# Kernel tuning notes

Hardware: AMD Instinct MI355X
Metric: run time of the kernel (lower is better)

The kernel has to match this reference:

```python
"""Hybrid decoder block: parallel sliding-window GQA-with-sinks and gated linear attention (GLA)
branches merged by per-channel sigmoid gates, followed by a SwiGLU FFN.

Inputs:  x (BATCH, SEQ, D_MODEL) float32, plus per-layer parameters stacked on a leading DEPTH axis.
Output:  (BATCH, SEQ, D_MODEL) float32.

Per layer:
  u = RMSNorm(h)
  [aq|ak|av|gq|gk|gv|g_lr|g_r|gate_a|gate_b] = u @ W_in      (single combined input projection)
  A = SWA-GQA(aq, ak, av; window 128, per-head sinks, NoPE)  -> D_MODEL wide
  G = GLA(gq, gk, gv, low-rank forget gate) -> per-head RMSNorm -> * silu(g_r) -> D_MODEL wide
  h = h + (sigmoid(gate_a) * A + sigmoid(gate_b) * G) @ W_out
  h = h + SwiGLU(RMSNorm(h))
final RMSNorm.
"""
import jax, jax.numpy as jnp
from jax import lax

D_MODEL = 2048
BATCH = 8
SEQ = 2048
DEPTH = 1

HEAD_DIM = 64
N_Q_HEADS = D_MODEL // HEAD_DIM
N_KV_HEADS = 4
GQA_GROUP = N_Q_HEADS // N_KV_HEADS
WINDOW = 128

GLA_HEADS = 4
GLA_DK = (D_MODEL // 2) // GLA_HEADS
GLA_DV = D_MODEL // GLA_HEADS
GLA_GATE_RANK = 16
GLA_GATE_NORMALIZER = 16.0
GLA_CHUNK = 64

FFN_HIDDEN = ((8 * D_MODEL // 3 + 255) // 256) * 256

RMS_EPS = 1e-6
MASK_VALUE = -1e30

IN_WIDTHS = (
    N_Q_HEADS * HEAD_DIM,
    N_KV_HEADS * HEAD_DIM,
    N_KV_HEADS * HEAD_DIM,
    GLA_HEADS * GLA_DK,
    GLA_HEADS * GLA_DK,
    GLA_HEADS * GLA_DV,
    GLA_GATE_RANK,
    GLA_HEADS * GLA_DV,
    D_MODEL,
    D_MODEL,
)
D_IN = sum(IN_WIDTHS)


def _rmsnorm(x, w):
    xf = x.astype(jnp.float32)
    y = xf * lax.rsqrt(jnp.mean(xf * xf, axis=-1, keepdims=True) + RMS_EPS)
    return (y * w.astype(jnp.float32)).astype(x.dtype)


def _split_offsets():
    offs, acc = [], 0
    for w in IN_WIDTHS[:-1]:
        acc += w
        offs.append(acc)
    return offs


def _swa_sink_attention(q, k, v, sinks):
    """Causal sliding-window GQA with learned per-head sink logits, banded 128-query blocks.
    q: (B,T,HQ*HD); k,v: (B,T,HKV*HD); sinks: (HQ,). Returns (B,T,HQ*HD)."""
    B, T = q.shape[0], q.shape[1]
    nb = T // WINDOW
    qb = q.reshape(B, nb, WINDOW, N_KV_HEADS, GQA_GROUP, HEAD_DIM)
    kb = k.reshape(B, nb, WINDOW, N_KV_HEADS, HEAD_DIM)
    vb = v.reshape(B, nb, WINDOW, N_KV_HEADS, HEAD_DIM)
    k_prev = jnp.concatenate([jnp.zeros_like(kb[:, :1]), kb[:, :-1]], axis=1)
    v_prev = jnp.concatenate([jnp.zeros_like(vb[:, :1]), vb[:, :-1]], axis=1)
    kk = jnp.concatenate([k_prev, kb], axis=2)
    vv = jnp.concatenate([v_prev, vb], axis=2)
    s = jnp.einsum('bnqhgd,bnkhd->bhgnqk', qb, kk).astype(jnp.float32) * (HEAD_DIM ** -0.5)
    qi = jnp.arange(WINDOW)[:, None]
    ki = jnp.arange(2 * WINDOW)[None, :]
    rel = qi + WINDOW - ki
    band = (rel >= 0) & (rel < WINDOW)
    blk = jnp.arange(nb)[:, None, None]
    mask = band[None] & ((blk > 0) | (ki[None] >= WINDOW))
    s = jnp.where(mask, s, MASK_VALUE)
    sink = sinks.astype(jnp.float32).reshape(N_KV_HEADS, GQA_GROUP)[None, :, :, None, None, None]
    sink = jnp.broadcast_to(sink, s.shape[:-1] + (1,))
    p = jax.nn.softmax(jnp.concatenate([s, sink], axis=-1), axis=-1)[..., :-1]
    o = jnp.einsum('bhgnqk,bnkhd->bnqhgd', p.astype(vv.dtype), vv)
    return o.reshape(B, T, N_Q_HEADS * HEAD_DIM)


def _gla(q, k, v, log_a):
    """Chunked gated linear attention.
    S_t = diag(alpha_t) S_{t-1} + k_t^T v_t ; o_t = q_t S_t / sqrt(dk).
    q,k,log_a: (B,T,H,DK); v: (B,T,H,DV). Returns (B,T,H,DV) float32."""
    B, T = q.shape[0], q.shape[1]
    nc = T // GLA_CHUNK

    def chunk(t, d):
        return t.astype(jnp.float32).reshape(B, nc, GLA_CHUNK, GLA_HEADS, d).transpose(0, 3, 1, 2, 4)

    qc = chunk(q, GLA_DK) * (GLA_DK ** -0.5)
    kc = chunk(k, GLA_DK)
    vc = chunk(v, GLA_DV)
    g = jnp.cumsum(chunk(log_a, GLA_DK), axis=3)
    g_last = g[..., -1:, :]
    q_dec = qc * jnp.exp(g)
    k_inv = kc * jnp.exp(-g)
    k_to_end = kc * jnp.exp(g_last - g)
    causal = jnp.tril(jnp.ones((GLA_CHUNK, GLA_CHUNK), dtype=bool))
    att = jnp.where(causal, jnp.einsum('bhnid,bhnjd->bhnij', q_dec, k_inv), 0.0)
    o_intra = jnp.einsum('bhnij,bhnjv->bhniv', att, vc)
    upd = jnp.einsum('bhnjd,bhnjv->bhndv', k_to_end, vc)
    decay = jnp.exp(g_last[..., 0, :])

    def step(state, inp):
        d_c, u_c = inp
        return d_c[..., None] * state + u_c, state

    s0 = jnp.zeros((B, GLA_HEADS, GLA_DK, GLA_DV), jnp.float32)
    _, s_prev = lax.scan(step, s0, (jnp.moveaxis(decay, 2, 0), jnp.moveaxis(upd, 2, 0)))
    s_prev = jnp.moveaxis(s_prev, 0, 2)
    o_inter = jnp.einsum('bhnid,bhndv->bhniv', q_dec, s_prev)
    o = o_intra + o_inter
    return o.transpose(0, 2, 3, 1, 4).reshape(B, T, GLA_HEADS, GLA_DV)


def setup_inputs(seed: int = 0) -> dict:
    key = jax.random.key(seed)
    ks = jax.random.split(key, 14)
    f32 = jnp.float32

    def normal(k, shape, scale):
        return jax.random.normal(k, shape, f32) * scale

    return {
        "x": jax.random.normal(ks[0], (BATCH, SEQ, D_MODEL), f32),
        "norm1_w": 1.0 + normal(ks[1], (DEPTH, D_MODEL), 0.02),
        "w_in": normal(ks[2], (DEPTH, D_MODEL, D_IN), D_MODEL ** -0.5),
        "gla_gate_w2": normal(ks[3], (DEPTH, GLA_GATE_RANK, GLA_HEADS * GLA_DK), GLA_GATE_RANK ** -0.5),
        "gla_gate_b": normal(ks[4], (DEPTH, GLA_HEADS * GLA_DK), 0.02),
        "attn_sinks": normal(ks[5], (DEPTH, N_Q_HEADS), 0.5),
        "gla_norm_w": 1.0 + normal(ks[6], (DEPTH, GLA_DV), 0.02),
        "w_out": normal(ks[7], (DEPTH, D_MODEL, D_MODEL), D_MODEL ** -0.5),
        "norm2_w": 1.0 + normal(ks[8], (DEPTH, D_MODEL), 0.02),
        "w_ffn_gate": normal(ks[9], (DEPTH, D_MODEL, FFN_HIDDEN), D_MODEL ** -0.5),
        "w_ffn_up": normal(ks[10], (DEPTH, D_MODEL, FFN_HIDDEN), D_MODEL ** -0.5),
        "w_ffn_down": normal(ks[11], (DEPTH, FFN_HIDDEN, D_MODEL), FFN_HIDDEN ** -0.5),
        "final_norm_w": 1.0 + normal(ks[12], (D_MODEL,), 0.02),
    }


def reference(x, norm1_w, w_in, gla_gate_w2, gla_gate_b, attn_sinks, gla_norm_w, w_out,
              norm2_w, w_ffn_gate, w_ffn_up, w_ffn_down, final_norm_w):
    B, T, _ = x.shape
    offs = _split_offsets()
    h = x
    for l in range(DEPTH):
        u = _rmsnorm(h, norm1_w[l])
        proj = u @ w_in[l]
        aq, ak, av, gq, gk, gv, g_lr, g_r, gate_a, gate_b = jnp.split(proj, offs, axis=-1)

        attn_o = _swa_sink_attention(aq, ak, av, attn_sinks[l])

        gate_logit = (g_lr @ gla_gate_w2[l] + gla_gate_b[l]).astype(jnp.float32)
        log_a = jax.nn.log_sigmoid(gate_logit) / GLA_GATE_NORMALIZER
        gla_o = _gla(gq.reshape(B, T, GLA_HEADS, GLA_DK),
                     gk.reshape(B, T, GLA_HEADS, GLA_DK),
                     gv.reshape(B, T, GLA_HEADS, GLA_DV),
                     log_a.reshape(B, T, GLA_HEADS, GLA_DK))
        gla_o = _rmsnorm(gla_o, gla_norm_w[l]).astype(x.dtype)
        gla_o = gla_o.reshape(B, T, GLA_HEADS * GLA_DV) * jax.nn.silu(g_r)

        merged = jax.nn.sigmoid(gate_a) * attn_o + jax.nn.sigmoid(gate_b) * gla_o
        h = h + merged @ w_out[l]

        v2 = _rmsnorm(h, norm2_w[l])
        ff = jax.nn.silu(v2 @ w_ffn_gate[l]) * (v2 @ w_ffn_up[l])
        h = h + ff @ w_ffn_down[l]
    return _rmsnorm(h, final_norm_w)
```

## Files before the change

### kernel.hip

```cpp
#include <hip/hip_runtime.h>
#include <cstdio>
#include <cstdint>

#ifndef MK_N_LAUNCHES
#define MK_N_LAUNCHES 1
#endif

namespace pg8 {
#define PG8_LAS __attribute__((address_space(3)))
typedef unsigned short bf16_t;
typedef short bf16x8 __attribute__((ext_vector_type(8)));
typedef float f32x4 __attribute__((ext_vector_type(4)));
typedef unsigned u32x4 __attribute__((ext_vector_type(4)));
constexpr int BM = 256, BK = 64, HALF = 128, HTB = HALF * BK * 2  , STAGE_BYTES = 8 * HTB, NXCD = 8, WGM = 8;

__host__ __device__ __forceinline__ int lds_byte(int r, int c) { const int st = (r >> 4) * 2 + (c >> 5), rr = r & 15, cc = c & 31, ob = rr * 64 + cc * 2; return st * 1024 + (ob ^ (((ob >> 9) & 1) << 5)); }
__host__ __device__ __forceinline__ void stage_rc(int b, int& R, int& C) { const int st = b / 1024, sb = b % 1024, swz = sb ^ (((sb >> 9) & 1) << 5); R = (st >> 1) * 16 + swz / 64; C = (st & 1) * 32 + (swz % 64) / 2; }
__host__ __device__ __forceinline__ int perm32(int rho) { const int n = rho >> 4, i = rho & 15; return 8 * (i >> 2) + 4 * n + (i & 3); }

struct Unit { int pm, pn; };
struct Gemm { const bf16_t* A; const bf16_t* Bt; int M, N, K; };

struct StaticOrder {
    int nM, nN, nwg, G, c;
    __host__ __device__ void init(int M, int N, int G_, int c_) { nM = M / BM; nN = N / BM; nwg = nM * nN; G = G_; c = c_; }
    __host__ __device__ bool next(int i, Unit& u) const {
        const long L = (long)i * G + c; if (L >= nwg) return false;
        int wgid = (int)L; { const int q = nwg / NXCD, r = nwg % NXCD, xcd = wgid % NXCD, off = wgid / NXCD; wgid = (xcd < r ? xcd * (q + 1) : r * (q + 1) + (xcd - r) * q) + off; }
        const int nig = WGM * nN, gid = wgid / nig, fm = gid * WGM, gsz = (nM - fm) < WGM ? (nM - fm) : WGM;
        u.pm = fm + ((wgid % nig) % gsz); u.pn = (wgid % nig) / gsz; return true;
    }
    __device__ __forceinline__ void a_ready(const Unit&) const {}
    __device__ __forceinline__ void done(const Unit&) const {}
};

__device__ __forceinline__ unsigned cvt_pk_bf16(float lo, float hi) { unsigned r; asm volatile("v_cvt_pk_bf16_f32 %0, %1, %2" : "=v"(r) : "v"(lo), "v"(hi)); return r; }
__device__ __forceinline__ float sum4(const f32x4 v) { return (v[0] + v[1]) + (v[2] + v[3]); }
__device__ __forceinline__ float sq4(const f32x4 v) { return (v[0] * v[0] + v[1] * v[1]) + (v[2] * v[2] + v[3] * v[3]); }
constexpr float RMS_EPS = 1e-6f;

struct EpiProj {
    static constexpr bool PERM = true, AFTER_DRAIN = false;
    bf16_t* O; int ldc; const float* rstd; float* glr; int glr_tile;
// ... 145 lines not shown
            PG8_LDA(At, 0, 1); PG8_STAGE(PG8_SA(0, 0), a2, voffA);
            PG8_BAR; PG8_WAIT_L(0); PG8_MMA(1, 0, At, B0); PG8_BAR; PG8_SCHED;
            PG8_STAGE(PG8_SB(0, 1), b2 + hstep, voffB);
            PG8_WAIT_V(6); PG8_BAR; PG8_MMA(1, 1, At, B1); PG8_BAR;
            PG8_LDB(B0, 1, 0); PG8_SCHED; PG8_LDA(At, 1, 0); PG8_STAGE(PG8_SA(0, 1), a2 + hstep, voffA);
            PG8_WAIT_L(8); PG8_BAR; PG8_WAIT_L(0); PG8_MMA(0, 0, At, B0); PG8_BAR; PG8_SCHED;
            PG8_LDB(B1, 1, 1); PG8_STAGE(PG8_SB(1, 0), b3, voffB);
            PG8_BAR; PG8_WAIT_L(0); PG8_MMA(0, 1, At, B1); PG8_BAR;
            PG8_LDA(At, 1, 1); PG8_STAGE(PG8_SA(1, 0), a3, voffA);
            PG8_BAR; PG8_WAIT_L(0); PG8_MMA(1, 0, At, B0); PG8_BAR; PG8_SCHED;
            PG8_STAGE(PG8_SB(1, 1), b3 + hstep, voffB);
            PG8_WAIT_V(6); PG8_BAR; PG8_MMA(1, 1, At, B1); PG8_BAR;
            }
        }
        if constexpr (ALIGN_EPI) { if (wr == 0) PG8_BAR; }
        if constexpr (!Epi::AFTER_DRAIN) { E(acc, cur, wr, wc, fr, fq); S.done(cur); }
        if (!has_next) break;
#pragma unroll
        for (int a = 0; a < 2; ++a)
#pragma unroll
            for (int b = 0; b < 2; ++b)
#pragma unroll
                for (int m = 0; m < 4; ++m)
#pragma unroll
                    for (int n = 0; n < 2; ++n) acc[a][b][m][n] = (f32x4){0.f, 0.f, 0.f, 0.f};
        cur = nxt; cA = nA; cB = nB; ++ui;
        if constexpr (ALIGN_EPI) { if (wr == 1) PG8_BAR; }
    }
    PG8_WAIT_V(0);
    if constexpr (!ALIGN_EPI) { if (wr == 0) PG8_BAR; }
    PG8_BAR;
// ... 37 lines not shown
constexpr size_t WS_GLR = 2 * MiB;
constexpr size_t WS_DEC = 3 * MiB;
constexpr size_t WS_SSQG = 4 * MiB;
constexpr size_t WS_SSQ2 = 6 * MiB;
constexpr size_t WS_SSQ3 = 8 * MiB;
constexpr size_t WS_WOUT = 10 * MiB;
constexpr size_t WS_WDOWN = 18 * MiB;
constexpr size_t WS_WIN = 40 * MiB;
constexpr size_t WS_PROJ = 92 * MiB;
constexpr size_t WS_H1 = WS_PROJ;
constexpr size_t WS_H1B = WS_PROJ + 128 * MiB;
constexpr size_t WS_FF = WS_PROJ + 192 * MiB;
constexpr size_t WS_END = 492 * MiB;
static_assert(WS_WIN + (size_t)NP1 * D * 2 <= WS_PROJ && WS_PROJ + (size_t)M * PW * 2 <= WS_END && WS_FF + (size_t)M * FF * 2 <= WS_END && WS_WDOWN + (size_t)D * FF * 2 <= WS_WIN, "ws map");
constexpr size_t OUT_XB = 0;
constexpr size_t OUT_WGU = 64 * MiB;
constexpr int CW_BAR = 1024;

constexpr int RING_BYTES = 131072, LDSCTL_OFF = RING_BYTES, MISC_OFF = LDSCTL_OFF + 320, LDS_BYTES = 147456;

#define GAS __attribute__((address_space(1)))
#define LAS __attribute__((address_space(3)))
typedef unsigned short bf16;
typedef unsigned v4u __attribute__((ext_vector_type(4)));
typedef unsigned v2u __attribute__((ext_vector_type(2)));
typedef float f32x4 __attribute__((ext_vector_type(4)));
typedef GAS unsigned gu32;
#define LDS_WAIT() asm volatile("s_waitcnt lgkmcnt(0)" ::: "memory")
#define VM_WAIT() asm volatile("s_waitcnt vmcnt(0)" ::: "memory")
__device__ __forceinline__ unsigned f2bf(float f) { unsigned u = __builtin_bit_cast(unsigned, f); return (u + 0x7fffu + ((u >> 16) & 1u)) >> 16; }
// ... 66 lines not shown
        }
    }
    __syncthreads();
}

struct Frame {
    LAS unsigned char* lds;
    volatile LAS unsigned* MISC;
    gu32* ctl;
    int tid, lane, wave, vcu, G;
    const float *x, *norm1_w, *w_in, *gate_w2, *gate_b, *sinks, *gnorm_w, *w_out, *norm2_w, *w_gate, *w_up, *w_down, *fnorm_w;
    float* out;
    unsigned char* ws;
    bf16 *Win_t, *Wout_t, *Wgu_t, *Wdown_t, *XB, *PROJ, *MERGED, *H1B, *FFB;
    float *RSTD1, *GLR, *DEC, *SSQG, *SSQ2, *SSQ3, *H1;
};

__device__ __forceinline__ float wave_sum(float v) {
#pragma unroll
    for (int o = 1; o < 64; o <<= 1) v += __shfl_xor(v, o);
    return v;
}

__device__ __forceinline__ void p0_transpose_item(const float* W, int ldw, int srccol, const float* kscale, int K, bf16* WTrow0, LAS float* scr, int k0, int lane) {
#pragma unroll 8
    for (int i = 0; i < 32; ++i) { const int kk = 2 * i + (lane >> 5); float v = 0.f;
        if (srccol >= 0) v = W[(size_t)(k0 + kk) * ldw + srccol];
        if (kscale) v *= kscale[k0 + kk];
        scr[kk * 33 + (lane & 31)] = v; }
    LDS_WAIT(); asm volatile("" ::: "memory");
    const int c = lane & 7;
#pragma unroll
    for (int j = 0; j < 4; ++j) { const int n = (lane >> 3) + 8 * j; const LAS float* s = scr + (8 * c) * 33 + n;
        v4u o; o.x = pk2(s[0 * 33], s[1 * 33]); o.y = pk2(s[2 * 33], s[3 * 33]); o.z = pk2(s[4 * 33], s[5 * 33]); o.w = pk2(s[6 * 33], s[7 * 33]);
        *(GAS v4u*)(WTrow0 + (size_t)n * K + k0 + 8 * c) = o; }
    LDS_WAIT(); asm volatile("" ::: "memory");
}
__device__ __forceinline__ void p0_prologue(Frame& F) {
    LAS float* scr = (LAS float*)(F.lds + F.wave * 16384);
    const int gw = F.vcu * NWAVES + F.wave, NGW = F.G * NWAVES;
    constexpr int I_IN = (D / 64) * (NP1 / 32), I_OUT = (D / 64) * (D / 32), I_GU = (D / 64) * (2 * FF / 32), I_DN = (FF / 64) * (D / 32);
    constexpr int NITEMS = I_IN + I_OUT + I_GU + I_DN;
    const int l31 = F.lane & 31;
    for (int it = gw; it < NITEMS; it += NGW) {
        int r = it;
        if (r < I_IN) { const int nblk = NP1 / 32, kb = r / nblk, nb = r % nblk, n = nb * 32 + l31;
            const int sc = n < SRC_GLR ? n : (n < PW ? n + GRANK : (n < PW + GRANK ? SRC_GLR + (n - PW) : -1));
            p0_transpose_item(F.w_in, DIN, sc, F.norm1_w, D, F.Win_t + (size_t)(nb * 32) * D, scr, kb * 64, F.lane); continue; }
        r -= I_IN;
        if (r < I_OUT) { const int nblk = D / 32, kb = r / nblk, nb = r % nblk;
            p0_transpose_item(F.w_out, D, nb * 32 + l31, nullptr, D, F.Wout_t + (size_t)(nb * 32) * D, scr, kb * 64, F.lane); continue; }
        r -= I_OUT;
        if (r < I_GU) { const int nblk = 2 * FF / 32, kb = r / nblk, nb = r % nblk, n0 = nb * 32, pn = n0 >> 8, bj = (n0 >> 7) & 1, hl = (n0 & 127) + l31;
            p0_transpose_item(bj ? F.w_up : F.w_gate, FF, pn * 128 + hl, F.norm2_w, D, F.Wgu_t + (size_t)n0 * D, scr, kb * 64, F.lane); continue; }
        r -= I_GU;
        { const int nblk = D / 32, kb = r / nblk, nb = r % nblk;
            p0_transpose_item(F.w_down, D, nb * 32 + l31, nullptr, FF, F.Wdown_t + (size_t)(nb * 32) * FF, scr, kb * 64, F.lane); }
    }
    for (int m = gw; m < M; m += NGW) {
        const GAS f32x4* xr = (const GAS f32x4*)(F.x + (size_t)m * D) + F.lane;
        f32x4 v[8]; float s = 0.f;
#pragma unroll
        for (int j = 0; j < 8; ++j) { v[j] = xr[64 * j]; s += (v[j].x * v[j].x + v[j].y * v[j].y) + (v[j].z * v[j].z + v[j].w * v[j].w); }
        s = wave_sum(s);
        if (F.lane == 0) F.RSTD1[m] = 1.0f / sqrtf(s * (1.0f / D) + RMS_EPS);
        GAS v2u* o8 = (GAS v2u*)(F.XB + (size_t)m * D) + F.lane;
#pragma unroll
        for (int j = 0; j < 8; ++j) { v2u w; w.x = pk2(v[j].x, v[j].y); w.y = pk2(v[j].z, v[j].w); o8[64 * j] = w; }
    }
}

__device__ __forceinline__ void p2_gla_naive(Frame& F) {
    float* al = (float*)(F.lds);
    float* kk = al + 256;
    float* qq = kk + 256;
    float* vv = qq + 256;
    float* red = vv + 64;
    const int tid = F.tid, lane = F.lane, wave = F.wave;
    const int vl = tid >> 3, dq = tid & 7;
    for (int unit = blockIdx.x; unit < BATCH * GH * 8; unit += gridDim.x) {
        const int b = unit >> 5, h = (unit >> 3) & 3, vs = unit & 7;
        float S[32];
#pragma unroll
// ... 88 lines not shown
            for (int d2 = 0; d2 < 32; ++d2) {
                const unsigned wa = *(const unsigned*)(prow + C_GA + cb + 2 * d2), wb = *(const unsigned*)(prow + C_GB + cb + 2 * d2);
                const unsigned wr_ = *(const unsigned*)(prow + C_GR + cb + 2 * d2), wg = *(const unsigned*)(prow + C_GV + cb + 2 * d2);
                const float gr0 = bflo(wr_), gr1 = bfhi(wr_);
                const float gl0 = bflo(wg) * rg * F.gnorm_w[g * HD + 2 * d2] * (gr0 * sigmoidf_(gr0));
                const float gl1 = bfhi(wg) * rg * F.gnorm_w[g * HD + 2 * d2 + 1] * (gr1 * sigmoidf_(gr1));
                const float m0 = sigmoidf_(bflo(wa)) * (o[2 * d2] * il) + sigmoidf_(bflo(wb)) * gl0;
                const float m1 = sigmoidf_(bfhi(wa)) * (o[2 * d2 + 1] * il) + sigmoidf_(bfhi(wb)) * gl1;
                *(unsigned*)(mrow + 2 * d2) = pk2(m0, m1);
            }
        }
    }
    __syncthreads();
}

typedef short bf16x8_t __attribute__((ext_vector_type(8)));
typedef short s16x4_t __attribute__((ext_vector_type(4)));
typedef float f32x16 __attribute__((ext_vector_type(16)));
__device__ __forceinline__ unsigned cvtpk(float lo, float hi) { typedef float f2 __attribute__((ext_vector_type(2))); typedef __bf16 b2 __attribute__((ext_vector_type(2)));
    f2 v = {lo, hi}; b2 b = __builtin_convertvector(v, b2); return __builtin_bit_cast(unsigned, b); }
__device__ __forceinline__ s16x4_t tr_read(LAS const unsigned char* p) { return __builtin_bit_cast(s16x4_t, __builtin_amdgcn_ds_read_tr16_b64_v4i16((LAS s16x4_t*)p)); }
__device__ __forceinline__ bf16x8_t cat8(s16x4_t lo, s16x4_t hi) { return __builtin_shufflevector(lo, hi, 0, 1, 2, 3, 4, 5, 6, 7); }
#define MFMA16(a, b, c) __builtin_amdgcn_mfma_f32_16x16x32_bf16((a), (b), (c), 0, 0, 0)
#define MFMA32(a, b, c) __builtin_amdgcn_mfma_f32_32x32x16_bf16((a), (b), (c), 0, 0, 0)

__device__ __forceinline__ void p2a_gla_prep(Frame& F) {
    LAS float* glr_s = (LAS float*)F.lds;
    LAS float* tot = glr_s + 64 * 16;
    const int tid = F.tid, cp = tid & 127, tg = tid >> 7, d0 = 2 * cp;
    for (int unit = F.vcu; unit < BATCH * 32 * GH; unit += F.G) {
        const int b = unit >> 7, c = (unit >> 2) & 31, h = unit & 3;
        const size_t row0 = (size_t)b * SEQ + c * GCHUNK;
        __syncthreads();
        if (tid < 256) ((LAS f32x4*)glr_s)[tid] = ((const f32x4*)(F.GLR + row0 * 16))[tid];
        float wa[16], wb[16];
#pragma unroll
        for (int r = 0; r < 16; ++r) { const float2 w = *(const float2*)(F.gate_w2 + r * (GH * GDK) + h * GDK + d0); wa[r] = w.x; wb[r] = w.y; }
        const float2 bb = *(const float2*)(F.gate_b + h * GDK + d0);
        __syncthreads();
        float ga[16], gb[16]; float ca = 0.f, cb = 0.f;
// ... 30 lines not shown
__device__ __forceinline__ void p2b_gla_main(Frame& F) {
    constexpr int QST = 528, VST = 144, AST = 144, OST = 272;
    constexpr int L_QD = 0, L_KI = 64 * QST, L_V = 2 * 64 * QST, L_ATT = L_V + 64 * VST, L_OP = L_ATT + 64 * AST, L_DEC = L_OP + 2 * 64 * OST, L_END = L_DEC + 1024;
    static_assert(L_END <= RING_BYTES, "gla lds");
    LAS unsigned char* lds = F.lds;
    const int tid = F.tid, lane = F.lane, w = F.wave, cw = w & 3, kh = w >> 2, c16 = lane & 15, g = lane >> 4, q4 = (lane & 15) >> 2, p4 = lane & 3;
    for (int i = tid; i < 64 * AST / 4; i += NTHREADS) ((LAS unsigned*)(lds + L_ATT))[i] = 0u;
    for (int unit = F.vcu; unit < BATCH * GH * 8; unit += F.G) {
        const int b = unit >> 5, h = (unit >> 3) & 3, vs = unit & 7;
        f32x4 S[8];
#pragma unroll
        for (int t = 0; t < 8; ++t) S[t] = (f32x4){0.f, 0.f, 0.f, 0.f};
        v4u pq[4], pk[4], pv; float pdec = 0.f;
        const bf16* gq0 = F.PROJ + (size_t)b * SEQ * PW + C_GQ + h * GDK;
        const bf16* gk0 = F.PROJ + (size_t)b * SEQ * PW + C_GK + h * GDK;
        bf16* gv0 = F.PROJ + (size_t)b * SEQ * PW + C_GV + h * GDV + vs * 64;
        const float* dec0 = F.DEC + (size_t)b * 32 * (GH * GDK) + h * GDK;
#define GLA_LOAD(c) do { const size_t r0_ = (size_t)(c) * GCHUNK; \
        _Pragma("unroll") for (int i_ = 0; i_ < 4; ++i_) { const int id_ = tid + NTHREADS * i_, row_ = id_ >> 5, ch_ = id_ & 31; \
            pq[i_] = *(const v4u*)(gq0 + (r0_ + row_) * PW + ch_ * 8); pk[i_] = *(const v4u*)(gk0 + (r0_ + row_) * PW + ch_ * 8); } \
        pv = *(const v4u*)(gv0 + (r0_ + (tid >> 3)) * PW + (tid & 7) * 8); \
        if (tid < 256) pdec = dec0[(size_t)(c) * (GH * GDK) + tid]; } while (0)
#define GLA_STORE() do { \
        _Pragma("unroll") for (int i_ = 0; i_ < 4; ++i_) { const int id_ = tid + NTHREADS * i_, row_ = id_ >> 5, ch_ = id_ & 31; \
            *(LAS v4u*)(lds + L_QD + row_ * QST + ch_ * 16) = pq[i_]; *(LAS v4u*)(lds + L_KI + row_ * QST + ch_ * 16) = pk[i_]; } \
        *(LAS v4u*)(lds + L_V + (tid >> 3) * VST + (tid & 7) * 16) = pv; \
        if (tid < 256) *(LAS float*)(lds + L_DEC + tid * 4) = pdec; } while (0)
        __syncthreads();
        GLA_LOAD(0); GLA_STORE();
        __syncthreads();
        for (int c = 0; c < SEQ / GCHUNK; ++c) {
// ... 28 lines not shown
                for (int r = 0; r < 4; ++r) *(LAS float*)(lds + L_OP + kh * 64 * OST + (16 * it + 4 * g + r) * OST + (16 * cw + c16) * 4) = oa[r];
            }
#pragma unroll
            for (int t = 0; t < 8; ++t) {
#pragma unroll
                for (int s = 0; s < 2; ++s) { const LAS unsigned char* kp = lds + L_KI + (32 * s + 8 * g + q4) * QST + (128 * kh + 16 * t + 4 * p4) * 2; S[t] = MFMA16(cat8(tr_read(kp), tr_read(kp + 4 * QST)), vf[s], S[t]); }
                const f32x4 dc = *(const LAS f32x4*)(lds + L_DEC + (128 * kh + 16 * t + 4 * g) * 4);
                S[t] = S[t] * dc;
            }
            __syncthreads();
            { const int row = tid >> 3, cg = tid & 7;
                const LAS f32x4* o0 = (const LAS f32x4*)(lds + L_OP + row * OST + cg * 32); const LAS f32x4* o1 = (const LAS f32x4*)(lds + L_OP + 64 * OST + row * OST + cg * 32);
                const f32x4 a = o0[0] + o1[0], bq = o0[1] + o1[1];
                v4u wv; wv.x = cvtpk(a[0], a[1]); wv.y = cvtpk(a[2], a[3]); wv.z = cvtpk(bq[0], bq[1]); wv.w = cvtpk(bq[2], bq[3]);
                const size_t grow = (size_t)c * GCHUNK + row;
                *(v4u*)(gv0 + grow * PW + cg * 8) = wv;
                float ss = (a[0] * a[0] + a[1] * a[1]) + (a[2] * a[2] + a[3] * a[3]) + (bq[0] * bq[0] + bq[1] * bq[1]) + (bq[2] * bq[2] + bq[3] * bq[3]);
                ss += __shfl_xor(ss, 1); ss += __shfl_xor(ss, 2); ss += __shfl_xor(ss, 4);
                if (cg == 0) F.SSQG[((size_t)b * SEQ + grow) * 32 + h * 8 + vs] = ss; }
            if (c + 1 < SEQ / GCHUNK) GLA_STORE();
            __syncthreads();
        }
#undef GLA_LOAD
#undef GLA_STORE
    }
}

__device__ __forceinline__ int crow(int r, int hi) { return (r & 3) + 8 * (r >> 2) + 4 * hi; }
__device__ __forceinline__ void p3_attn(Frame& F) {
    constexpr int KST = 144, VST = 192;
    constexpr int L_K = 0, L_V = 256 * KST, L_OST = L_V + 256 * VST, L_WSF = L_OST + 8 * 4096, L_END = L_WSF + 8 * 128;
// ... 1 lines not shown
    LAS unsigned char* lds = F.lds;
    const int tid = F.tid, lane = F.lane, w = F.wave, r32 = lane & 31, hi = lane >> 5, q4 = (lane & 15) >> 2, p4 = lane & 3, blk = (lane >> 4) & 1;
    constexpr float C2 = 0.125f * 1.4426950408889634f, LOG2E = 1.4426950408889634f, NEG = -1e30f;
    LAS unsigned char* ost = lds + L_OST + w * 4096;
    LAS float* wsf = (LAS float*)(lds + L_WSF + w * 128);
    for (int unit = F.vcu; unit < BATCH * 16 * NKVH; unit += F.G) {
        const int b = unit >> 6, nb = (unit >> 2) & 15, kvh = unit & 3;
        __syncthreads();
#pragma unroll
        for (int i = 0; i < 4; ++i) { const int id = tid + NTHREADS * i, row = id >> 3, ch = id & 7; const int tok = (nb - 1) * WIN + row;
            v4u kv = {0u, 0u, 0u, 0u}, vv = {0u, 0u, 0u, 0u};
            if (tok >= 0) { const bf16* prow = F.PROJ + ((size_t)b * SEQ + tok) * PW + kvh * HD + ch * 8; kv = *(const v4u*)(prow + C_AK); vv = *(const v4u*)(prow + C_AV); }
            *(LAS v4u*)(lds + L_K + row * KST + ch * 16) = kv; *(LAS v4u*)(lds + L_V + row * VST + ch * 16) = vv; }
        __syncthreads();
        const int hq = kvh * GQA + w;
        const float sink2 = F.sinks[hq] * LOG2E;
        float gw8[8];
        { const f32x4 g0 = *(const f32x4*)(F.gnorm_w + w * HD + (lane & 7) * 8), g1 = *(const f32x4*)(F.gnorm_w + w * HD + (lane & 7) * 8 + 4);
            gw8[0] = g0[0]; gw8[1] = g0[1]; gw8[2] = g0[2]; gw8[3] = g0[3]; gw8[4] = g1[0]; gw8[5] = g1[1]; gw8[6] = g1[2]; gw8[7] = g1[3]; }
        for (int qt = 0; qt < 4; ++qt) {
            const size_t rowq = (size_t)b * SEQ + nb * WIN + 32 * qt;
            bf16x8_t qf[4];
#pragma unroll
            for (int s = 0; s < 4; ++s) qf[s] = *(const bf16x8_t*)(F.PROJ + (rowq + r32) * PW + C_AQ + hq * HD + 16 * s + 8 * hi);
            const int kt_lo = (nb == 0 && qt < 4) ? 4 - qt : 0;
            f32x16 sc[5];
#pragma unroll
            for (int k5 = 0; k5 < 5; ++k5) {
#pragma unroll
                for (int r = 0; r < 16; ++r) sc[k5][r] = NEG;
// ... 34 lines not shown
                    }
                }
            }
            lsum += __shfl_xor(lsum, 32);
            lsum += __builtin_amdgcn_exp2f(sink2 - mx);
            if (hi == 0) wsf[r32] = 1.0f / lsum;
#pragma unroll
            for (int r = 0; r < 16; ++r) { const int qr = crow(r, hi); const float rl = wsf[qr];
                *(LAS unsigned short*)(ost + qr * 128 + r32 * 2) = (unsigned short)f2bf(o[0][r] * rl);
                *(LAS unsigned short*)(ost + qr * 128 + (32 + r32) * 2) = (unsigned short)f2bf(o[1][r] * rl); }
#pragma unroll
            for (int i = 0; i < 4; ++i) { const int id = lane + 64 * i, row = id >> 3, ch = id & 7;
                const v4u av = *(const LAS v4u*)(ost + row * 128 + ch * 16);
                const size_t tok = rowq + row; const int cb = hq * HD + ch * 8;
                const bf16* prow = F.PROJ + tok * PW + cb;
                const v4u ga = *(const v4u*)(prow + C_GA), gb = *(const v4u*)(prow + C_GB), gr = *(const v4u*)(prow + C_GR), gg = *(const v4u*)(prow + C_GV);
                const f32x4 s0 = *(const f32x4*)(F.SSQG + tok * 32 + kvh * 8), s1 = *(const f32x4*)(F.SSQG + tok * 32 + kvh * 8 + 4);
                const float rg = 1.0f / sqrtf(((s0[0] + s0[1]) + (s0[2] + s0[3]) + (s1[0] + s1[1]) + (s1[2] + s1[3])) * (1.0f / GDV) + RMS_EPS);
                float res[8];
#pragma unroll
                for (int j = 0; j < 4; ++j) {
                    const float a0 = bflo(av[j]), a1 = bfhi(av[j]), x0 = bflo(gr[j]), x1 = bfhi(gr[j]);
                    const float l0 = bflo(gg[j]) * rg * gw8[2 * j] * (x0 * sigmoidf_(x0)), l1 = bfhi(gg[j]) * rg * gw8[2 * j + 1] * (x1 * sigmoidf_(x1));
                    res[2 * j] = sigmoidf_(bflo(ga[j])) * a0 + sigmoidf_(bflo(gb[j])) * l0;
                    res[2 * j + 1] = sigmoidf_(bfhi(ga[j])) * a1 + sigmoidf_(bfhi(gb[j])) * l1;
                }
                v4u ov; ov.x = cvtpk(res[0], res[1]); ov.y = cvtpk(res[2], res[3]); ov.z = cvtpk(res[4], res[5]); ov.w = cvtpk(res[6], res[7]);
                *(v4u*)(F.MERGED + tok * D + cb) = ov; }
        }
    }
    __syncthreads();
// ... 19 lines not shown
    extern __shared__ __attribute__((aligned(16))) unsigned char lds[];
    Frame F;
    F.lds = (LAS unsigned char*)lds;
    F.MISC = (volatile LAS unsigned*)(F.lds + MISC_OFF);
    F.tid = threadIdx.x; F.lane = F.tid & 63; F.wave = __builtin_amdgcn_readfirstlane(F.tid >> 6);
    F.G = gridDim.x; { const int bx = blockIdx.x; F.vcu = (F.G % 8 == 0) ? (bx % 8) * (F.G / 8) + bx / 8 : bx; }
    unsigned char* ws = args.ws;
    F.ws = ws; F.ctl = (gu32*)(ws + WS_CTL);
    F.x = args.in[0]; F.norm1_w = args.in[1]; F.w_in = args.in[2]; F.gate_w2 = args.in[3]; F.gate_b = args.in[4]; F.sinks = args.in[5]; F.gnorm_w = args.in[6];
    F.w_out = args.in[7]; F.norm2_w = args.in[8]; F.w_gate = args.in[9]; F.w_up = args.in[10]; F.w_down = args.in[11]; F.fnorm_w = args.in[12];
    F.out = args.out;
    F.Win_t = (bf16*)(ws + WS_WIN); F.Wout_t = (bf16*)(ws + WS_WOUT); F.Wdown_t = (bf16*)(ws + WS_WDOWN); F.Wgu_t = (bf16*)((unsigned char*)args.out + OUT_WGU);
    F.XB = (bf16*)((unsigned char*)args.out + OUT_XB); F.MERGED = F.XB; F.PROJ = (bf16*)(ws + WS_PROJ); F.H1B = (bf16*)(ws + WS_H1B); F.FFB = (bf16*)(ws + WS_FF);
    F.RSTD1 = (float*)(ws + WS_RSTD1); F.GLR = (float*)(ws + WS_GLR); F.DEC = (float*)(ws + WS_DEC); F.SSQG = (float*)(ws + WS_SSQG); F.SSQ2 = (float*)(ws + WS_SSQ2); F.SSQ3 = (float*)(ws + WS_SSQ3);
    F.H1 = (float*)(ws + WS_H1);
    for (int u = F.tid; u < (LDS_BYTES - LDSCTL_OFF) / 4; u += NTHREADS) ((LAS unsigned*)(F.lds + LDSCTL_OFF))[u] = 0u;
    __syncthreads();
    XcdBarrier bar; bar.bar = (unsigned*)(F.ctl + CW_BAR); bar.x = 0; bar.st = nullptr;
    if (N_LAUNCHES == 1) bar = xcd_barrier_post((unsigned*)(F.ctl + CW_BAR), F.MISC + 8);
    const int lo = args.ph_lo, hi = args.ph_hi;
#define IN(k) (lo <= (k) && (k) < hi)
#define SEAM(k) do { if (IN(k) && IN((k) + 1)) xcd_barrier(bar); } while (0)

    if (IN(0)) { p0_prologue(F); SEAM(0); }
    if (IN(1)) {
        pg8::Gemm g{F.XB, F.Win_t, M, NP1, D}; pg8::StaticOrder S; S.init(M, NP1, F.G, (int)blockIdx.x);
        pg8::EpiProj E{F.PROJ, PW, F.RSTD1, F.GLR, PW / 256};
        pg8::gemm_phase<pg8::EpiProj, pg8::StaticOrder, true, true>(F.lds, g, S, E);
        SEAM(1);
    }
#if GLA_OPT
    if (IN(2)) { p2a_gla_prep(F); SEAM(2); }
    if (IN(3)) { p2b_gla_main(F); SEAM(3); }
#else
    if (IN(2)) { SEAM(2); }
    if (IN(3)) { p2_gla_naive(F); SEAM(3); }
#endif
#if ATT_OPT
    if (IN(4)) { p3_attn(F); SEAM(4); }
#else
    if (IN(4)) { p3_attn_naive(F); SEAM(4); }
#endif
    if (IN(5)) {
        pg8::Gemm g{F.MERGED, F.Wout_t, M, D, D}; pg8::StaticOrder S; S.init(M, D, F.G, (int)blockIdx.x);
        pg8::EpiRes E{F.x, F.H1, F.H1B, D, F.SSQ2};
        pg8::gemm_phase<pg8::EpiRes, pg8::StaticOrder, true, true>(F.lds, g, S, E);
        SEAM(5);
    }
    if (IN(6)) {
        pg8::Gemm g{F.H1B, F.Wgu_t, M, 2 * FF, D}; pg8::StaticOrder S; S.init(M, 2 * FF, F.G, (int)blockIdx.x);
        pg8::EpiSwiGLU E{F.FFB, FF, F.SSQ2, 1.0f / D};
        pg8::gemm_phase<pg8::EpiSwiGLU, pg8::StaticOrder, true, true>(F.lds, g, S, E);
        SEAM(6);
    }
    if (IN(7)) {
        pg8::Gemm g{F.FFB, F.Wdown_t, M, D, FF}; pg8::StaticOrder S; S.init(M, D, F.G, (int)blockIdx.x);
        pg8::EpiRes E{F.H1, F.out, nullptr, D, F.SSQ3};
        pg8::gemm_phase<pg8::EpiRes, pg8::StaticOrder, true, true>(F.lds, g, S, E);
        SEAM(7);
    }
    if (IN(8)) { p7_final_norm(F); }
#undef IN
#undef SEAM
}

extern "C" void kernel_launch(void* const* d_in, const int* in_sizes, int n_in, void* d_out, int out_size, void* d_ws, size_t ws_size, hipStream_t stream) {
    static int grid = 0;
    if (grid == 0) {
        if (n_in != 13 || in_sizes[0] != M * D || out_size != M * D || ws_size < WS_END) { fprintf(stderr, "kernel_launch: unexpected shapes (n_in %d, in0 %d, out %d, ws %zu)\n", n_in, n_in > 0 ? in_sizes[0] : -1, out_size, ws_size); grid = -1; return; }
        int dev = 0, cus = 0, per_cu = 0;
        if (hipGetDevice(&dev) != hipSuccess || hipDeviceGetAttribute(&cus, hipDeviceAttributeMultiprocessorCount, dev) != hipSuccess) { grid = -1; return; }
        if (hipFuncSetAttribute((const void*)hybrid_fwd, hipFuncAttributeMaxDynamicSharedMemorySize, LDS_BYTES) != hipSuccess) { fprintf(stderr, "kernel_launch: hipFuncSetAttribute failed\n"); grid = -1; return; }
        if (hipOccupancyMaxActiveBlocksPerMultiprocessor(&per_cu, (const void*)hybrid_fwd, NTHREADS, LDS_BYTES) != hipSuccess || per_cu < 1) { fprintf(stderr, "kernel_launch: occupancy query reports %d\n", per_cu); }
// ... 12 lines not shown
```

Baseline: 2.426 ms.

## Vectorize weight transpose prologue, split GLA output buffers, add phase-repeat probes

The weight transpose prologue now handles 64x64 tiles. It loads float4 rows, converts to bf16 into LDS, and transposes with ds_read_tr16 into 16-byte global stores, replacing the old scalar strided loads through a float scratch. GLA outputs now go to separate buffers (heads 0-2 in the freed W_in region, head 3 in the output buffer) instead of overwriting the gv columns of PROJ, which shortens the stride of the merge reads in attention. Compile-time probe switches (REPEAT_PHASE, EPI_TWICE) are also added to repeat a phase or epilogue for timing. These are off by default.

After: 2.280 ms. 1.06x faster.

```diff
diff --git a/kernel.hip b/kernel.hip
--- a/kernel.hip
+++ b/kernel.hip
@@ -22,11 +22,11 @@
 struct Gemm { const bf16_t* A; const bf16_t* Bt; int M, N, K; };
 
 struct StaticOrder {
-    int nM, nN, nwg, G, c;
-    __host__ __device__ void init(int M, int N, int G_, int c_) { nM = M / BM; nN = N / BM; nwg = nM * nN; G = G_; c = c_; }
+    int nM, nN, nwg, G, c, rep;
+    __host__ __device__ void init(int M, int N, int G_, int c_, int rep_ = 1) { nM = M / BM; nN = N / BM; nwg = nM * nN; G = G_; c = c_; rep = rep_; }
     __host__ __device__ bool next(int i, Unit& u) const {
-        const long L = (long)i * G + c; if (L >= nwg) return false;
-        int wgid = (int)L; { const int q = nwg / NXCD, r = nwg % NXCD, xcd = wgid % NXCD, off = wgid / NXCD; wgid = (xcd < r ? xcd * (q + 1) : r * (q + 1) + (xcd - r) * q) + off; }
+        const long L = (long)i * G + c; if (L >= (long)nwg * rep) return false;
+        int wgid = (int)(L % nwg); { const int q = nwg / NXCD, r = nwg % NXCD, xcd = wgid % NXCD, off = wgid / NXCD; wgid = (xcd < r ? xcd * (q + 1) : r * (q + 1) + (xcd - r) * q) + off; }
         const int nig = WGM * nN, gid = wgid / nig, fm = gid * WGM, gsz = (nM - fm) < WGM ? (nM - fm) : WGM;
         u.pm = fm + ((wgid % nig) % gsz); u.pn = (wgid % nig) / gsz; return true;
     }
@@ -202,7 +202,11 @@
             }
         }
         if constexpr (ALIGN_EPI) { if (wr == 0) PG8_BAR; }
-        if constexpr (!Epi::AFTER_DRAIN) { E(acc, cur, wr, wc, fr, fq); S.done(cur); }
+        if constexpr (!Epi::AFTER_DRAIN) { E(acc, cur, wr, wc, fr, fq);
+#if defined(EPI_TWICE)
+            asm volatile("" ::: "memory"); E(acc, cur, wr, wc, fr, fq);
+#endif
+            S.done(cur); }
         if (!has_next) break;
 #pragma unroll
         for (int a = 0; a < 2; ++a)
@@ -270,6 +274,7 @@
 constexpr size_t WS_END = 492 * MiB;
 static_assert(WS_WIN + (size_t)NP1 * D * 2 <= WS_PROJ && WS_PROJ + (size_t)M * PW * 2 <= WS_END && WS_FF + (size_t)M * FF * 2 <= WS_END && WS_WDOWN + (size_t)D * FF * 2 <= WS_WIN, "ws map");
 constexpr size_t OUT_XB = 0;
+constexpr size_t OUT_G3 = 108 * MiB;
 constexpr size_t OUT_WGU = 64 * MiB;
 constexpr int CW_BAR = 1024;
 
@@ -366,6 +371,7 @@
     unsigned char* ws;
     bf16 *Win_t, *Wout_t, *Wgu_t, *Wdown_t, *XB, *PROJ, *MERGED, *H1B, *FFB;
     float *RSTD1, *GLR, *DEC, *SSQG, *SSQ2, *SSQ3, *H1;
+    bf16 *G012, *G3;
 };
 
 __device__ __forceinline__ float wave_sum(float v) {
@@ -374,40 +380,57 @@
     return v;
 }
 
-__device__ __forceinline__ void p0_transpose_item(const float* W, int ldw, int srccol, const float* kscale, int K, bf16* WTrow0, LAS float* scr, int k0, int lane) {
-#pragma unroll 8
-    for (int i = 0; i < 32; ++i) { const int kk = 2 * i + (lane >> 5); float v = 0.f;
-        if (srccol >= 0) v = W[(size_t)(k0 + kk) * ldw + srccol];
-        if (kscale) v *= kscale[k0 + kk];
-        scr[kk * 33 + (lane & 31)] = v; }
+typedef short bf16x8_t __attribute__((ext_vector_type(8)));
+typedef short s16x4_t __attribute__((ext_vector_type(4)));
+typedef float f32x16 __attribute__((ext_vector_type(16)));
+__device__ __forceinline__ unsigned cvtpk(float lo, float hi) { typedef float f2 __attribute__((ext_vector_type(2))); typedef __bf16 b2 __attribute__((ext_vector_type(2)));
+    f2 v = {lo, hi}; b2 b = __builtin_convertvector(v, b2); return __builtin_bit_cast(unsigned, b); }
+__device__ __forceinline__ s16x4_t tr_read(LAS const unsigned char* p) { return __builtin_bit_cast(s16x4_t, __builtin_amdgcn_ds_read_tr16_b64_v4i16((LAS s16x4_t*)p)); }
+__device__ __forceinline__ bf16x8_t cat8(s16x4_t lo, s16x4_t hi) { return __builtin_shufflevector(lo, hi, 0, 1, 2, 3, 4, 5, 6, 7); }
+#define MFMA16(a, b, c) __builtin_amdgcn_mfma_f32_16x16x32_bf16((a), (b), (c), 0, 0, 0)
+#define MFMA32(a, b, c) __builtin_amdgcn_mfma_f32_32x32x16_bf16((a), (b), (c), 0, 0, 0)
+
+__device__ __forceinline__ void p0_transpose_item(const float* srcp, int ldw, const float* kscale, int K, bf16* WTrow0, LAS unsigned char* scr, int k0, int lane) {
+    constexpr int RS = 144;
+    const int kr = lane >> 4, n4 = (lane & 15) * 4;
+    f32x4 v[16];
+#pragma unroll
+    for (int i = 0; i < 16; ++i) { v[i] = (f32x4){0.f, 0.f, 0.f, 0.f}; if (srcp) v[i] = *(const f32x4*)(srcp + (size_t)(k0 + 4 * i + kr) * ldw); }
+    if (kscale) {
+#pragma unroll
+        for (int i = 0; i < 16; ++i) v[i] = v[i] * kscale[k0 + 4 * i + kr];
+    }
+#pragma unroll
+    for (int i = 0; i < 16; ++i) { v2u w; w.x = cvtpk(v[i][0], v[i][1]); w.y = cvtpk(v[i][2], v[i][3]); *(LAS v2u*)(scr + (4 * i + kr) * RS + n4 * 2) = w; }
+    const int G = lane >> 4, i16 = lane & 15, q = i16 >> 2, p = i16 & 3;
+#pragma unroll
+    for (int ng = 0; ng < 4; ++ng)
+#pragma unroll
+        for (int u = 0; u < 2; ++u) { const LAS unsigned char* rp = scr + (8 * (G + 4 * u) + q) * RS + (16 * ng + 4 * p) * 2;
+            const bf16x8_t t = cat8(tr_read(rp), tr_read(rp + 4 * RS));
+            *(GAS bf16x8_t*)(WTrow0 + (size_t)(16 * ng + i16) * K + k0 + 8 * (G + 4 * u)) = t; }
     LDS_WAIT(); asm volatile("" ::: "memory");
-    const int c = lane & 7;
-#pragma unroll
-    for (int j = 0; j < 4; ++j) { const int n = (lane >> 3) + 8 * j; const LAS float* s = scr + (8 * c) * 33 + n;
-        v4u o; o.x = pk2(s[0 * 33], s[1 * 33]); o.y = pk2(s[2 * 33], s[3 * 33]); o.z = pk2(s[4 * 33], s[5 * 33]); o.w = pk2(s[6 * 33], s[7 * 33]);
-        *(GAS v4u*)(WTrow0 + (size_t)n * K + k0 + 8 * c) = o; }
-    LDS_WAIT(); asm volatile("" ::: "memory");
 }
 __device__ __forceinline__ void p0_prologue(Frame& F) {
-    LAS float* scr = (LAS float*)(F.lds + F.wave * 16384);
+    LAS unsigned char* scr = F.lds + F.wave * 16384;
     const int gw = F.vcu * NWAVES + F.wave, NGW = F.G * NWAVES;
-    constexpr int I_IN = (D / 64) * (NP1 / 32), I_OUT = (D / 64) * (D / 32), I_GU = (D / 64) * (2 * FF / 32), I_DN = (FF / 64) * (D / 32);
+    constexpr int I_IN = (D / 64) * (NP1 / 64), I_OUT = (D / 64) * (D / 64), I_GU = (D / 64) * (2 * FF / 64), I_DN = (FF / 64) * (D / 64);
     constexpr int NITEMS = I_IN + I_OUT + I_GU + I_DN;
-    const int l31 = F.lane & 31;
+    const int n4 = (F.lane & 15) * 4;
     for (int it = gw; it < NITEMS; it += NGW) {
         int r = it;
-        if (r < I_IN) { const int nblk = NP1 / 32, kb = r / nblk, nb = r % nblk, n = nb * 32 + l31;
+        if (r < I_IN) { const int nblk = NP1 / 64, kb = r / nblk, nb = r % nblk, n = nb * 64 + n4;
             const int sc = n < SRC_GLR ? n : (n < PW ? n + GRANK : (n < PW + GRANK ? SRC_GLR + (n - PW) : -1));
-            p0_transpose_item(F.w_in, DIN, sc, F.norm1_w, D, F.Win_t + (size_t)(nb * 32) * D, scr, kb * 64, F.lane); continue; }
+            p0_transpose_item(sc >= 0 ? F.w_in + sc : nullptr, DIN, F.norm1_w, D, F.Win_t + (size_t)(nb * 64) * D, scr, kb * 64, F.lane); continue; }
         r -= I_IN;
-        if (r < I_OUT) { const int nblk = D / 32, kb = r / nblk, nb = r % nblk;
-            p0_transpose_item(F.w_out, D, nb * 32 + l31, nullptr, D, F.Wout_t + (size_t)(nb * 32) * D, scr, kb * 64, F.lane); continue; }
+        if (r < I_OUT) { const int nblk = D / 64, kb = r / nblk, nb = r % nblk;
+            p0_transpose_item(F.w_out + nb * 64 + n4, D, nullptr, D, F.Wout_t + (size_t)(nb * 64) * D, scr, kb * 64, F.lane); continue; }
         r -= I_OUT;
-        if (r < I_GU) { const int nblk = 2 * FF / 32, kb = r / nblk, nb = r % nblk, n0 = nb * 32, pn = n0 >> 8, bj = (n0 >> 7) & 1, hl = (n0 & 127) + l31;
-            p0_transpose_item(bj ? F.w_up : F.w_gate, FF, pn * 128 + hl, F.norm2_w, D, F.Wgu_t + (size_t)n0 * D, scr, kb * 64, F.lane); continue; }
+        if (r < I_GU) { const int nblk = 2 * FF / 64, kb = r / nblk, nb = r % nblk, n0 = nb * 64, pn = n0 >> 8, bj = (n0 >> 7) & 1, hl = (n0 & 127) + n4;
+            p0_transpose_item((bj ? F.w_up : F.w_gate) + pn * 128 + hl, FF, F.norm2_w, D, F.Wgu_t + (size_t)n0 * D, scr, kb * 64, F.lane); continue; }
         r -= I_GU;
-        { const int nblk = D / 32, kb = r / nblk, nb = r % nblk;
-            p0_transpose_item(F.w_down, D, nb * 32 + l31, nullptr, FF, F.Wdown_t + (size_t)(nb * 32) * FF, scr, kb * 64, F.lane); }
+        { const int nblk = D / 64, kb = r / nblk, nb = r % nblk;
+            p0_transpose_item(F.w_down + nb * 64 + n4, D, nullptr, FF, F.Wdown_t + (size_t)(nb * 64) * FF, scr, kb * 64, F.lane); }
     }
     for (int m = gw; m < M; m += NGW) {
         const GAS f32x4* xr = (const GAS f32x4*)(F.x + (size_t)m * D) + F.lane;
@@ -418,7 +441,7 @@
         if (F.lane == 0) F.RSTD1[m] = 1.0f / sqrtf(s * (1.0f / D) + RMS_EPS);
         GAS v2u* o8 = (GAS v2u*)(F.XB + (size_t)m * D) + F.lane;
 #pragma unroll
-        for (int j = 0; j < 8; ++j) { v2u w; w.x = pk2(v[j].x, v[j].y); w.y = pk2(v[j].z, v[j].w); o8[64 * j] = w; }
+        for (int j = 0; j < 8; ++j) { v2u w; w.x = cvtpk(v[j].x, v[j].y); w.y = cvtpk(v[j].z, v[j].w); o8[64 * j] = w; }
     }
 }
 
@@ -537,16 +560,6 @@
     __syncthreads();
 }
 
-typedef short bf16x8_t __attribute__((ext_vector_type(8)));
-typedef short s16x4_t __attribute__((ext_vector_type(4)));
-typedef float f32x16 __attribute__((ext_vector_type(16)));
-__device__ __forceinline__ unsigned cvtpk(float lo, float hi) { typedef float f2 __attribute__((ext_vector_type(2))); typedef __bf16 b2 __attribute__((ext_vector_type(2)));
-    f2 v = {lo, hi}; b2 b = __builtin_convertvector(v, b2); return __builtin_bit_cast(unsigned, b); }
-__device__ __forceinline__ s16x4_t tr_read(LAS const unsigned char* p) { return __builtin_bit_cast(s16x4_t, __builtin_amdgcn_ds_read_tr16_b64_v4i16((LAS s16x4_t*)p)); }
-__device__ __forceinline__ bf16x8_t cat8(s16x4_t lo, s16x4_t hi) { return __builtin_shufflevector(lo, hi, 0, 1, 2, 3, 4, 5, 6, 7); }
-#define MFMA16(a, b, c) __builtin_amdgcn_mfma_f32_16x16x32_bf16((a), (b), (c), 0, 0, 0)
-#define MFMA32(a, b, c) __builtin_amdgcn_mfma_f32_32x32x16_bf16((a), (b), (c), 0, 0, 0)
-
 __device__ __forceinline__ void p2a_gla_prep(Frame& F) {
     LAS float* glr_s = (LAS float*)F.lds;
     LAS float* tot = glr_s + 64 * 16;
@@ -607,7 +620,9 @@
         v4u pq[4], pk[4], pv; float pdec = 0.f;
         const bf16* gq0 = F.PROJ + (size_t)b * SEQ * PW + C_GQ + h * GDK;
         const bf16* gk0 = F.PROJ + (size_t)b * SEQ * PW + C_GK + h * GDK;
-        bf16* gv0 = F.PROJ + (size_t)b * SEQ * PW + C_GV + h * GDV + vs * 64;
+        const bf16* gv0 = F.PROJ + (size_t)b * SEQ * PW + C_GV + h * GDV + vs * 64;
+        const int gpitch = (h < 3) ? 1536 : 512;
+        bf16* go0 = ((h < 3) ? F.G012 + h * GDV : F.G3) + (size_t)b * SEQ * gpitch + vs * 64;
         const float* dec0 = F.DEC + (size_t)b * 32 * (GH * GDK) + h * GDK;
 #define GLA_LOAD(c) do { const size_t r0_ = (size_t)(c) * GCHUNK; \
         _Pragma("unroll") for (int i_ = 0; i_ < 4; ++i_) { const int id_ = tid + NTHREADS * i_, row_ = id_ >> 5, ch_ = id_ & 31; \
@@ -666,7 +681,7 @@
                 const f32x4 a = o0[0] + o1[0], bq = o0[1] + o1[1];
                 v4u wv; wv.x = cvtpk(a[0], a[1]); wv.y = cvtpk(a[2], a[3]); wv.z = cvtpk(bq[0], bq[1]); wv.w = cvtpk(bq[2], bq[3]);
                 const size_t grow = (size_t)c * GCHUNK + row;
-                *(v4u*)(gv0 + grow * PW + cg * 8) = wv;
+                *(v4u*)(go0 + grow * gpitch + cg * 8) = wv;
                 float ss = (a[0] * a[0] + a[1] * a[1]) + (a[2] * a[2] + a[3] * a[3]) + (bq[0] * bq[0] + bq[1] * bq[1]) + (bq[2] * bq[2] + bq[3] * bq[3]);
                 ss += __shfl_xor(ss, 1); ss += __shfl_xor(ss, 2); ss += __shfl_xor(ss, 4);
                 if (cg == 0) F.SSQG[((size_t)b * SEQ + grow) * 32 + h * 8 + vs] = ss; }
@@ -698,6 +713,7 @@
             *(LAS v4u*)(lds + L_K + row * KST + ch * 16) = kv; *(LAS v4u*)(lds + L_V + row * VST + ch * 16) = vv; }
         __syncthreads();
         const int hq = kvh * GQA + w;
+        const int gpitch = (kvh < 3) ? 1536 : 512; const bf16* gsrc = ((kvh < 3) ? F.G012 + kvh * GDV : F.G3) + w * HD;
         const float sink2 = F.sinks[hq] * LOG2E;
         float gw8[8];
         { const f32x4 g0 = *(const f32x4*)(F.gnorm_w + w * HD + (lane & 7) * 8), g1 = *(const f32x4*)(F.gnorm_w + w * HD + (lane & 7) * 8 + 4);
@@ -762,7 +778,7 @@
                 const v4u av = *(const LAS v4u*)(ost + row * 128 + ch * 16);
                 const size_t tok = rowq + row; const int cb = hq * HD + ch * 8;
                 const bf16* prow = F.PROJ + tok * PW + cb;
-                const v4u ga = *(const v4u*)(prow + C_GA), gb = *(const v4u*)(prow + C_GB), gr = *(const v4u*)(prow + C_GR), gg = *(const v4u*)(prow + C_GV);
+                const v4u ga = *(const v4u*)(prow + C_GA), gb = *(const v4u*)(prow + C_GB), gr = *(const v4u*)(prow + C_GR), gg = *(const v4u*)(gsrc + tok * gpitch + ch * 8);
                 const f32x4 s0 = *(const f32x4*)(F.SSQG + tok * 32 + kvh * 8), s1 = *(const f32x4*)(F.SSQG + tok * 32 + kvh * 8 + 4);
                 const float rg = 1.0f / sqrtf(((s0[0] + s0[1]) + (s0[2] + s0[3]) + (s1[0] + s1[1]) + (s1[2] + s1[3])) * (1.0f / GDV) + RMS_EPS);
                 float res[8];
@@ -812,49 +828,62 @@
     F.XB = (bf16*)((unsigned char*)args.out + OUT_XB); F.MERGED = F.XB; F.PROJ = (bf16*)(ws + WS_PROJ); F.H1B = (bf16*)(ws + WS_H1B); F.FFB = (bf16*)(ws + WS_FF);
     F.RSTD1 = (float*)(ws + WS_RSTD1); F.GLR = (float*)(ws + WS_GLR); F.DEC = (float*)(ws + WS_DEC); F.SSQG = (float*)(ws + WS_SSQG); F.SSQ2 = (float*)(ws + WS_SSQ2); F.SSQ3 = (float*)(ws + WS_SSQ3);
     F.H1 = (float*)(ws + WS_H1);
+    F.G012 = (bf16*)(ws + WS_WIN); F.G3 = (bf16*)((unsigned char*)args.out + OUT_G3);
     for (int u = F.tid; u < (LDS_BYTES - LDSCTL_OFF) / 4; u += NTHREADS) ((LAS unsigned*)(F.lds + LDSCTL_OFF))[u] = 0u;
     __syncthreads();
     XcdBarrier bar; bar.bar = (unsigned*)(F.ctl + CW_BAR); bar.x = 0; bar.st = nullptr;
     if (N_LAUNCHES == 1) bar = xcd_barrier_post((unsigned*)(F.ctl + CW_BAR), F.MISC + 8);
     const int lo = args.ph_lo, hi = args.ph_hi;
 #define IN(k) (lo <= (k) && (k) < hi)
+#ifndef REPEAT_PHASE
+#define REPEAT_PHASE -1
+#endif
+#define REP(k) for (int rep_ = 0; rep_ < ((k) == REPEAT_PHASE ? 2 : 1); ++rep_)
 #define SEAM(k) do { if (IN(k) && IN((k) + 1)) xcd_barrier(bar); } while (0)
 
-    if (IN(0)) { p0_prologue(F); SEAM(0); }
+    if (IN(0)) { REP(0) p0_prologue(F); SEAM(0); }
     if (IN(1)) {
-        pg8::Gemm g{F.XB, F.Win_t, M, NP1, D}; pg8::StaticOrder S; S.init(M, NP1, F.G, (int)blockIdx.x);
+        {
+        pg8::Gemm g{F.XB, F.Win_t, M, NP1, D}; pg8::StaticOrder S; S.init(M, NP1, F.G, (int)blockIdx.x, REPEAT_PHASE == 1 ? 2 : 1);
         pg8::EpiProj E{F.PROJ, PW, F.RSTD1, F.GLR, PW / 256};
         pg8::gemm_phase<pg8::EpiProj, pg8::StaticOrder, true, true>(F.lds, g, S, E);
+        }
         SEAM(1);
     }
 #if GLA_OPT
     if (IN(2)) { p2a_gla_prep(F); SEAM(2); }
-    if (IN(3)) { p2b_gla_main(F); SEAM(3); }
+    if (IN(3)) { REP(3) p2b_gla_main(F); SEAM(3); }
 #else
     if (IN(2)) { SEAM(2); }
     if (IN(3)) { p2_gla_naive(F); SEAM(3); }
 #endif
 #if ATT_OPT
-    if (IN(4)) { p3_attn(F); SEAM(4); }
+    if (IN(4)) { REP(4) p3_attn(F); SEAM(4); }
 #else
     if (IN(4)) { p3_attn_naive(F); SEAM(4); }
 #endif
     if (IN(5)) {
-        pg8::Gemm g{F.MERGED, F.Wout_t, M, D, D}; pg8::StaticOrder S; S.init(M, D, F.G, (int)blockIdx.x);
+        {
+        pg8::Gemm g{F.MERGED, F.Wout_t, M, D, D}; pg8::StaticOrder S; S.init(M, D, F.G, (int)blockIdx.x, REPEAT_PHASE == 5 ? 2 : 1);
         pg8::EpiRes E{F.x, F.H1, F.H1B, D, F.SSQ2};
         pg8::gemm_phase<pg8::EpiRes, pg8::StaticOrder, true, true>(F.lds, g, S, E);
+        }
         SEAM(5);
     }
     if (IN(6)) {
-        pg8::Gemm g{F.H1B, F.Wgu_t, M, 2 * FF, D}; pg8::StaticOrder S; S.init(M, 2 * FF, F.G, (int)blockIdx.x);
+        {
+        pg8::Gemm g{F.H1B, F.Wgu_t, M, 2 * FF, D}; pg8::StaticOrder S; S.init(M, 2 * FF, F.G, (int)blockIdx.x, REPEAT_PHASE == 6 ? 2 : 1);
         pg8::EpiSwiGLU E{F.FFB, FF, F.SSQ2, 1.0f / D};
         pg8::gemm_phase<pg8::EpiSwiGLU, pg8::StaticOrder, true, true>(F.lds, g, S, E);
+        }
         SEAM(6);
     }
     if (IN(7)) {
-        pg8::Gemm g{F.FFB, F.Wdown_t, M, D, FF}; pg8::StaticOrder S; S.init(M, D, F.G, (int)blockIdx.x);
+        {
+        pg8::Gemm g{F.FFB, F.Wdown_t, M, D, FF}; pg8::StaticOrder S; S.init(M, D, F.G, (int)blockIdx.x, REPEAT_PHASE == 7 ? 2 : 1);
         pg8::EpiRes E{F.H1, F.out, nullptr, D, F.SSQ3};
         pg8::gemm_phase<pg8::EpiRes, pg8::StaticOrder, true, true>(F.lds, g, S, E);
+        }
         SEAM(7);
     }
     if (IN(8)) { p7_final_norm(F); }
```
